# Performance work log

Hardware: AMD Instinct MI355X
Metric: run time of the kernel (lower is better)

The kernel has to match this reference:

```python
"""Hybrid bidirectional encoder trunk (DEPTH layers), applied to two request batches with shared weights.

Inputs : x_prompt (BATCH, SEQ, D_MODEL), x_sample (DEC_BATCH, DEC_SEQ, D_MODEL), stacked weights.
Outputs: (y_prompt (BATCH, SEQ, D_MODEL), y_sample (DEC_BATCH, DEC_SEQ, D_MODEL)).

Each layer (post-norm, DeepNorm residual scaling x <- LN(alpha*x + f(x))):
  half-step SwiGLU FFN (residual weight 1/2)
  token mixing: even layers = bidirectional chunkwise retention || short gated conv (parallel head groups)
                odd layers  = 2-D Fourier mixing || chunked spatial-gating MLP (parallel head groups)
  half-step SwiGLU FFN (residual weight 1/2)
"""
import jax, jax.numpy as jnp
from jax import lax


D_MODEL = 1024
BATCH = 8
SEQ = 4096
DEPTH = 2
DEC_BATCH = 4
DEC_SEQ = 4096

GROUP_DIM = 128
MIX_WIDTH = D_MODEL
RET_HEADS = 4
RET_DK = 128
RET_DV = 128
RET_WIDTH = RET_HEADS * RET_DV
RET_CHUNK = 128
ROPE_BASE = 10000.0
CONV_WIDTH = MIX_WIDTH - RET_WIDTH
CONV_K = 3
FOURIER_GROUPS = 4
FOURIER_WIDTH = FOURIER_GROUPS * GROUP_DIM
SGU_GROUPS = 4
SGU_WIDTH = SGU_GROUPS * GROUP_DIM
SGU_CHUNK = 128
D_FF = 2816
AB_IN = 4 * RET_WIDTH + 3 * CONV_WIDTH
CD_IN = FOURIER_WIDTH + 2 * SGU_WIDTH
N_EVEN = (DEPTH + 1) // 2
N_ODD = DEPTH // 2
DN_ALPHA = (2.0 * DEPTH) ** 0.25
DN_BETA = (8.0 * DEPTH) ** -0.25
LN_EPS = 1e-5


def _layer_norm(x, g, b):
    xf = x.astype(jnp.float32)
    mu = jnp.mean(xf, -1, keepdims=True)
    var = jnp.mean(jnp.square(xf - mu), -1, keepdims=True)
    y = (xf - mu) * lax.rsqrt(var + LN_EPS) * g.astype(jnp.float32) + b.astype(jnp.float32)
    return y.astype(x.dtype)


def _swiglu(x, wg, wu, wd):
    return (jax.nn.silu(x @ wg) * (x @ wu)) @ wd


def _rotary(t, cos, sin):
    t1, t2 = jnp.split(t, 2, axis=-1)
    return jnp.concatenate([t1 * cos - t2 * sin, t2 * cos + t1 * sin], axis=-1)


def _retention_one_direction(q, k, v, log_gamma, include_diag):
    bsz, s, h, dk = q.shape
    dv = v.shape[-1]
    c = RET_CHUNK
    n = s // c

    def chunks(t):
        return t.reshape(bsz, n, c, h, t.shape[-1]).transpose(1, 0, 3, 2, 4)

    idx = jnp.arange(c, dtype=jnp.float32)
    diff = idx[:, None] - idx[None, :]
    mask = (diff >= 0) if include_diag else (diff > 0)
    intra = jnp.where(mask, jnp.exp(log_gamma[:, None, None] * jnp.maximum(diff, 0.0)), 0.0)
    q_decay = jnp.exp(log_gamma[:, None] * (idx + 1.0))[..., None]
    k_decay = jnp.exp(log_gamma[:, None] * (c - 1.0 - idx))[..., None]
    chunk_decay = jnp.exp(log_gamma * c)[:, None, None]

    def step(state, qkv):
        qc, kc, vc = qkv
        scores = jnp.einsum('bhid,bhjd->bhij', qc, kc) * intra
        out = (jnp.einsum('bhij,bhjv->bhiv', scores, vc)
               + jnp.einsum('bhid,bhdv->bhiv', qc * q_decay, state))
        state = state * chunk_decay + jnp.einsum('bhjd,bhjv->bhdv', kc * k_decay, vc)
        return state, out

    state0 = jnp.zeros((bsz, h, dk, dv), jnp.float32)
    _, out = lax.scan(step, state0, (chunks(q), chunks(k), chunks(v)))
    return out.transpose(1, 0, 3, 2, 4).reshape(bsz, s, h, dv)


def _mixer_retention_conv(x, w_in, w_out, decay_fwd, decay_bwd, conv_w):
    bsz, s, _ = x.shape
    proj = x @ w_in
    q, k, v, g, gate_b, gate_c, hc = jnp.split(
        proj, [RET_WIDTH, 2 * RET_WIDTH, 3 * RET_WIDTH, 4 * RET_WIDTH,
               4 * RET_WIDTH + CONV_WIDTH, 4 * RET_WIDTH + 2 * CONV_WIDTH], axis=-1)
    pos = jnp.arange(s, dtype=jnp.float32)
    inv_freq = ROPE_BASE ** (-jnp.arange(0, RET_DK, 2, dtype=jnp.float32) / RET_DK)
    ang = pos[:, None] * inv_freq[None, :]
    cos = jnp.cos(ang)[:, None, :]
    sin = jnp.sin(ang)[:, None, :]
    qh = _rotary(q.reshape(bsz, s, RET_HEADS, RET_DK).astype(jnp.float32), cos, sin)
    kh = _rotary(k.reshape(bsz, s, RET_HEADS, RET_DK).astype(jnp.float32), cos, sin) * (RET_DK ** -0.5)
    vh = v.reshape(bsz, s, RET_HEADS, RET_DV).astype(jnp.float32)
    lg_f = jax.nn.log_sigmoid(decay_fwd.astype(jnp.float32))
    lg_b = jax.nn.log_sigmoid(decay_bwd.astype(jnp.float32))
    o_fwd = _retention_one_direction(qh, kh, vh, lg_f, True)
    o_bwd = jnp.flip(_retention_one_direction(jnp.flip(qh, 1), jnp.flip(kh, 1), jnp.flip(vh, 1), lg_b, False), 1)
    o = o_fwd + o_bwd
    mu = jnp.mean(o, -1, keepdims=True)
    var = jnp.mean(jnp.square(o - mu), -1, keepdims=True)
    o = ((o - mu) * lax.rsqrt(var + LN_EPS)).reshape(bsz, s, RET_WIDTH).astype(x.dtype)
    ret_out = jax.nn.silu(g) * o
    z = gate_c * hc
    zp = jnp.pad(z, ((0, 0), (1, 1), (0, 0)))
    conv = conv_w[0] * zp[:, :-2] + conv_w[1] * zp[:, 1:-1] + conv_w[2] * zp[:, 2:]
    conv_out = gate_b * conv
    return jnp.concatenate([ret_out, conv_out], axis=-1) @ w_out


def _mixer_fourier_sgu(x, w_in, w_out, sgu_ln_g, sgu_ln_b, sgu_w, sgu_b):
    bsz, s, _ = x.shape
    proj = x @ w_in
    f_in, u, v = jnp.split(proj, [FOURIER_WIDTH, FOURIER_WIDTH + SGU_WIDTH], axis=-1)
    f = f_in.reshape(bsz, s, FOURIER_GROUPS, GROUP_DIM).astype(jnp.float32)
    f_out = jnp.real(jnp.fft.fft2(f, axes=(1, 3), norm='ortho')).reshape(bsz, s, FOURIER_WIDTH).astype(x.dtype)
    u = jax.nn.gelu(u)
    v = _layer_norm(jax.nn.gelu(v), sgu_ln_g, sgu_ln_b)
    vc = v.reshape(bsz, s // SGU_CHUNK, SGU_CHUNK, SGU_GROUPS, GROUP_DIM)
    sg = jnp.einsum('gij,bnjgc->bnigc', sgu_w, vc) + sgu_b.T[:, :, None]
    d_out = u * sg.reshape(bsz, s, SGU_WIDTH)
    return jnp.concatenate([f_out, d_out], axis=-1) @ w_out


def _trunk(x, ffn_w_gate, ffn_w_up, ffn_w_down, ln_g, ln_b, ab_w_in, ab_w_out, ret_decay_fwd,
           ret_decay_bwd, conv_w, cd_w_in, cd_w_out, sgu_ln_g, sgu_ln_b, sgu_w, sgu_b):
    for layer in range(DEPTH):
        ffn1 = _swiglu(x, ffn_w_gate[layer, 0], ffn_w_up[layer, 0], ffn_w_down[layer, 0])
        x = _layer_norm(DN_ALPHA * x + 0.5 * ffn1, ln_g[layer, 0], ln_b[layer, 0])
        i = layer // 2
        if layer % 2 == 0:
            mix = _mixer_retention_conv(x, ab_w_in[i], ab_w_out[i], ret_decay_fwd[i], ret_decay_bwd[i], conv_w[i])
        else:
            mix = _mixer_fourier_sgu(x, cd_w_in[i], cd_w_out[i], sgu_ln_g[i], sgu_ln_b[i], sgu_w[i], sgu_b[i])
        x = _layer_norm(DN_ALPHA * x + mix, ln_g[layer, 1], ln_b[layer, 1])
        ffn2 = _swiglu(x, ffn_w_gate[layer, 1], ffn_w_up[layer, 1], ffn_w_down[layer, 1])
        x = _layer_norm(DN_ALPHA * x + 0.5 * ffn2, ln_g[layer, 2], ln_b[layer, 2])
    return x


def setup_inputs(seed: int = 0) -> dict:
    key = jax.random.key(seed)
    ks = jax.random.split(key, 20)
    f32 = jnp.float32
    nrm = lambda k, shape, scale: jax.random.normal(k, shape, f32) * scale
    heads = jnp.arange(RET_HEADS, dtype=f32)
    decay_base = jnp.log(2.0 ** (5.0 + heads) - 1.0)
    return {
        'x_prompt': nrm(ks[0], (BATCH, SEQ, D_MODEL), 1.0),
        'x_sample': nrm(ks[1], (DEC_BATCH, DEC_SEQ, D_MODEL), 1.0),
        'ffn_w_gate': nrm(ks[2], (DEPTH, 2, D_MODEL, D_FF), D_MODEL ** -0.5),
        'ffn_w_up': nrm(ks[3], (DEPTH, 2, D_MODEL, D_FF), D_MODEL ** -0.5),
        'ffn_w_down': nrm(ks[4], (DEPTH, 2, D_FF, D_MODEL), DN_BETA * D_FF ** -0.5),
        'ln_g': 1.0 + nrm(ks[5], (DEPTH, 3, D_MODEL), 0.02),
        'ln_b': nrm(ks[6], (DEPTH, 3, D_MODEL), 0.02),
        'ab_w_in': nrm(ks[7], (N_EVEN, D_MODEL, AB_IN), D_MODEL ** -0.5),
        'ab_w_out': nrm(ks[8], (N_EVEN, MIX_WIDTH, D_MODEL), DN_BETA * MIX_WIDTH ** -0.5),
        'ret_decay_fwd': decay_base[None, :] + nrm(ks[9], (N_EVEN, RET_HEADS), 0.1),
        'ret_decay_bwd': decay_base[None, :] + nrm(ks[10], (N_EVEN, RET_HEADS), 0.1),
        'conv_w': nrm(ks[11], (N_EVEN, CONV_K, CONV_WIDTH), CONV_K ** -0.5),
        'cd_w_in': nrm(ks[12], (N_ODD, D_MODEL, CD_IN), D_MODEL ** -0.5),
        'cd_w_out': nrm(ks[13], (N_ODD, MIX_WIDTH, D_MODEL), DN_BETA * MIX_WIDTH ** -0.5),
        'sgu_ln_g': 1.0 + nrm(ks[14], (N_ODD, SGU_WIDTH), 0.02),
        'sgu_ln_b': nrm(ks[15], (N_ODD, SGU_WIDTH), 0.02),
        'sgu_w': nrm(ks[16], (N_ODD, SGU_GROUPS, SGU_CHUNK, SGU_CHUNK), SGU_CHUNK ** -0.5),
        'sgu_b': 1.0 + nrm(ks[17], (N_ODD, SGU_GROUPS, SGU_CHUNK), 0.02),
    }


def reference(x_prompt, x_sample, ffn_w_gate, ffn_w_up, ffn_w_down, ln_g, ln_b, ab_w_in, ab_w_out,
              ret_decay_fwd, ret_decay_bwd, conv_w, cd_w_in, cd_w_out, sgu_ln_g, sgu_ln_b, sgu_w, sgu_b):
    y_prompt = _trunk(x_prompt, ffn_w_gate, ffn_w_up, ffn_w_down, ln_g, ln_b, ab_w_in, ab_w_out,
                      ret_decay_fwd, ret_decay_bwd, conv_w, cd_w_in, cd_w_out, sgu_ln_g, sgu_ln_b, sgu_w, sgu_b)
    y_sample = _trunk(x_sample, ffn_w_gate, ffn_w_up, ffn_w_down, ln_g, ln_b, ab_w_in, ab_w_out,
                      ret_decay_fwd, ret_decay_bwd, conv_w, cd_w_in, cd_w_out, sgu_ln_g, sgu_ln_b, sgu_w, sgu_b)
    return (y_prompt, y_sample)
```

## Files before the change

### kernel.hip

```cpp
#include <hip/hip_runtime.h>
#include <hip/hip_cooperative_groups.h>
#include <cstdio>
#include <cstdint>
namespace cg = cooperative_groups;


#define DI __device__ __forceinline__
#define LAS __attribute__((address_space(3)))
typedef unsigned short bf16_t;
typedef short bf16x8 __attribute__((ext_vector_type(8)));
typedef short s16x4 __attribute__((ext_vector_type(4)));
typedef float f32x4 __attribute__((ext_vector_type(4)));
typedef float f32x2 __attribute__((ext_vector_type(2)));
typedef unsigned u32x4 __attribute__((ext_vector_type(4)));
typedef unsigned u32x2 __attribute__((ext_vector_type(2)));

constexpr int T = 49152, TP = 32768, D = 1024, FF = 2816, SEQ = 4096;
constexpr int ABN = 3584;
constexpr int SLAB = 16384;
constexpr float DN_ALPHA = 1.41421356237309515f;
constexpr float LN_EPS = 1e-5f;
constexpr float KSCALE = 0.08838834764831845f;
constexpr float FSCALE = 0.0013810679320049757f;
constexpr int VTS = 17424;
// ... 516 lines not shown
#pragma unroll
            for (int q = 0; q < 4; ++q) { const size_t e = e0 + q * NT; if (e < NV) { u32x4 o; o.x = pk2(a[q][0], a[q][1]); o.y = pk2(a[q][2], a[q][3]); o.z = pk2(b[q][0], b[q][1]); o.w = pk2(b[q][2], b[q][3]);
                *(u32x4*)(xb + e * 8) = o; } }
        }
    }
    {
        bf16_t* dft = (bf16_t*)(ws + WS_DFT);
        for (size_t e = gtid; e < (size_t)4096 * 512; e += NT) {
            const int r = (int)(e >> 9), s0 = (int)(e & 511) * 8, k = r & 2047; float v[8];
#pragma unroll
            for (int j = 0; j < 8; ++j) { const int m = (k * (s0 + j)) & 4095; v[j] = ctab[r < 2048 ? m : ((m - 1024) & 4095)]; }
            u32x4 o; o.x = pk2(v[0], v[1]); o.y = pk2(v[2], v[3]); o.z = pk2(v[4], v[5]); o.w = pk2(v[6], v[7]);
            *(u32x4*)(dft + (size_t)r * 4096 + s0) = o;
        }
    }
    {
        float* rc = (float*)(ws + WS_ROPE); float* rs = rc + 4096 * 64;
        for (size_t e = gtid; e < (size_t)4096 * 64; e += NT) {
            const int pos = (int)(e >> 6), i = (int)(e & 63);
            const float invf = exp2f(-(float)i * 0.2076205059304601f);
            const float ang = (float)pos * invf;
            const float nn = rintf(ang * 0.15915494309189535f);
            float r = fmaf(-nn, 6.2831854820251465f, ang); r = fmaf(-nn, -1.7484555e-7f, r);
            const float a = r * 0.3183098861837907f;
            rc[e] = cospif(a); rs[e] = sinpif(a);
        }
    }
    __syncthreads();
    {
        bf16_t* wf1 = (bf16_t*)(ws + WS_WF1); const float* W = p.in(I_CDI);
        LAS float* Wl = (LAS float*)lds;
        LAS f32x2* tw2 = (LAS f32x2*)(lds + 8320);
        if (tid < 128) tw2[tid] = (f32x2){ctab[tid * 32], ctab[(tid * 32 - 1024) & 4095]};
        for (int item = blockIdx.x; item < 256; item += G) {
            const int g = item & 3, d0 = (item >> 2) * 16;
            { const int dd = tid >> 5, c4 = tid & 31; const f32x4 w = *(const f32x4*)(W + (size_t)(d0 + dd) * 1536 + g * 128 + 4 * c4);
              Wl[dd * 129 + 4 * c4] = w[0]; Wl[dd * 129 + 4 * c4 + 1] = w[1]; Wl[dd * 129 + 4 * c4 + 2] = w[2]; Wl[dd * 129 + 4 * c4 + 3] = w[3]; }
            __syncthreads();
            const int dd = tid & 15, lb = tid >> 4;
            for (int k = 0; k < 3; ++k) {
                if (k == 2 && lb != 0) break;
                const int l = k == 2 ? 64 : lb + 32 * k; float ac = 0.f, as = 0.f; int m = 0;
#pragma unroll 8
                for (int c = 0; c < 128; ++c) { const f32x2 t = tw2[m]; const float w = Wl[dd * 129 + c]; ac += w * t[0]; as += w * t[1]; m = (m + l) & 127; }
                bf16_t* o = wf1 + (size_t)(g * 128) * 1024 + d0 + dd;
                o[(size_t)l * 1024] = f2bf(ac); o[(size_t)(512 + l) * 1024] = f2bf(-as);
                if (l > 0 && l < 64) { o[(size_t)(128 - l) * 1024] = f2bf(ac); o[(size_t)(512 + 128 - l) * 1024] = f2bf(as); }
            }
            __syncthreads();
        }
    }
    {
        bf16_t* sw = (bf16_t*)(ws + WS_SGUW);
        for (size_t e = gtid; e < (size_t)65536; e += NT) sw[e] = f2bf(p.in(I_SW)[e]);
    }
}

DI void phase_ln(float* x, bf16_t* xb, const float* g, const float* b, bool final_f32, int nrows = T) {
    int tid_ = threadIdx.x; asm volatile("" : "+v"(tid_));
    const int tid = tid_, lane = tid & 63, wave = tid >> 6;
    f32x4 g4[4], b4[4];
#pragma unroll
    for (int j = 0; j < 4; ++j) { g4[j] = ((const f32x4*)g)[lane + 64 * j]; b4[j] = ((const f32x4*)b)[lane + 64 * j]; }
    const int NW = gridDim.x * 8;
    for (int row0 = blockIdx.x * 8 + wave; row0 < nrows; row0 += 2 * NW) {
        const int row1 = row0 + NW; const bool has1 = row1 < nrows;
        f32x4* xr0 = (f32x4*)(x + (size_t)row0 * D) + lane; f32x4* xr1 = (f32x4*)(x + (size_t)(has1 ? row1 : row0) * D) + lane;
        f32x4 v[4], w[4]; float s = 0.f, s1 = 0.f;
#pragma unroll
        for (int j = 0; j < 4; ++j) { v[j] = xr0[64 * j]; w[j] = xr1[64 * j]; }
#pragma unroll
        for (int j = 0; j < 4; ++j) { s += (v[j][0] + v[j][1]) + (v[j][2] + v[j][3]); s1 += (w[j][0] + w[j][1]) + (w[j][2] + w[j][3]); }
#pragma unroll
        for (int o = 1; o < 64; o <<= 1) { s += __shfl_xor(s, o); s1 += __shfl_xor(s1, o); }
        const float mean = s * (1.0f / D), mean1 = s1 * (1.0f / D); float q = 0.f, q1 = 0.f;
#pragma unroll
        for (int j = 0; j < 4; ++j) { v[j] = v[j] - mean; q += (v[j][0] * v[j][0] + v[j][1] * v[j][1]) + (v[j][2] * v[j][2] + v[j][3] * v[j][3]);
            w[j] = w[j] - mean1; q1 += (w[j][0] * w[j][0] + w[j][1] * w[j][1]) + (w[j][2] * w[j][2] + w[j][3] * w[j][3]); }
#pragma unroll
        for (int o = 1; o < 64; o <<= 1) { q += __shfl_xor(q, o); q1 += __shfl_xor(q1, o); }
        const float rstd = 1.0f / sqrtf(q * (1.0f / D) + LN_EPS), rstd1 = 1.0f / sqrtf(q1 * (1.0f / D) + LN_EPS);
        u32x2* o8 = (u32x2*)(xb + (size_t)row0 * D) + lane; u32x2* o81 = (u32x2*)(xb + (size_t)row1 * D) + lane;
#pragma unroll
        for (int j = 0; j < 4; ++j) { const f32x4 y = v[j] * rstd * g4[j] + b4[j];
            if (final_f32) xr0[64 * j] = y; else { u32x2 t; t.x = pk2(y[0], y[1]); t.y = pk2(y[2], y[3]); o8[64 * j] = t; } }
        if (has1) {
#pragma unroll
            for (int j = 0; j < 4; ++j) { const f32x4 y = w[j] * rstd1 * g4[j] + b4[j];
                if (final_f32) xr1[64 * j] = y; else { u32x2 t; t.x = pk2(y[0], y[1]); t.y = pk2(y[2], y[3]); o81[64 * j] = t; } }
        }
    }
}

DI float log_sigmoid_f(float x) { return -log1pf(expf(-x)); }
constexpr int LP = 136;

template <bool TRANSPOSED>
DI void load_k_rot(const bf16_t* pj, int h, int n, const float* rc, const float* rs, LAS bf16_t* dst, int tid) {
#pragma unroll
    for (int it = 0; it < 2; ++it) {
        const int idx = tid + 512 * it; const int j = TRANSPOSED ? (idx & 127) : (idx >> 3), c8 = TRANSPOSED ? (idx >> 7) : (idx & 7);
        const bf16_t* kp = pj + (size_t)j * ABN + 512 + h * 128 + 8 * c8;
        const u32x4 k1 = *(const u32x4*)kp, k2 = *(const u32x4*)(kp + 64);
        const int pos = n * 128 + j; const float* cp = rc + pos * 64 + 8 * c8; const float* sp = rs + pos * 64 + 8 * c8;
        const f32x4 ca = *(const f32x4*)cp, cb = *(const f32x4*)(cp + 4), sa = *(const f32x4*)sp, sb = *(const f32x4*)(sp + 4);
        float o1[8], o2[8];
#pragma unroll
        for (int e = 0; e < 8; ++e) {
            const unsigned w1 = k1[e >> 1], w2 = k2[e >> 1]; const float t1 = (e & 1) ? bfhi(w1) : bflo(w1), t2 = (e & 1) ? bfhi(w2) : bflo(w2);
            const float c = e < 4 ? ca[e & 3] : cb[e & 3], s = e < 4 ? sa[e & 3] : sb[e & 3];
            o1[e] = (t1 * c - t2 * s) * KSCALE; o2[e] = (t2 * c + t1 * s) * KSCALE;
        }
        if (TRANSPOSED) {
#pragma unroll
            for (int e = 0; e < 8; ++e) { dst[(8 * c8 + e) * LP + j] = f2bf(o1[e]); dst[(64 + 8 * c8 + e) * LP + j] = f2bf(o2[e]); }
        } else {
            u32x4 a, b; a.x = pk2(o1[0], o1[1]); a.y = pk2(o1[2], o1[3]); a.z = pk2(o1[4], o1[5]); a.w = pk2(o1[6], o1[7]);
            b.x = pk2(o2[0], o2[1]); b.y = pk2(o2[2], o2[3]); b.z = pk2(o2[4], o2[5]); b.w = pk2(o2[6], o2[7]);
            *(LAS u32x4*)(dst + j * LP + 8 * c8) = a; *(LAS u32x4*)(dst + j * LP + 64 + 8 * c8) = b;
        }
    }
}
DI void load_tile_T(const bf16_t* src, int ld, LAS bf16_t* VT, int tid) {
#pragma unroll
    for (int it = 0; it < 4; ++it) {
        const int idx = tid + 512 * it, j = idx & 127, c = idx >> 7;
        const u32x4 v = *(const u32x4*)(src + (size_t)j * ld + 8 * c);
#pragma unroll
        for (int e = 0; e < 8; ++e) { const unsigned w = v[e >> 1]; VT[(8 * c + e) * LP + j] = (bf16_t)((e & 1) ? (w >> 16) : (w & 0xffffu)); }
    }
}

DI void tr_read8(unsigned addr, u32x2 (&r)[8]) {
    asm volatile("ds_read_b64_tr_b16 %0, %8\n\tds_read_b64_tr_b16 %1, %8 offset:1088\n\tds_read_b64_tr_b16 %2, %8 offset:8704\n\tds_read_b64_tr_b16 %3, %8 offset:9792\n\t"
                 "ds_read_b64_tr_b16 %4, %8 offset:17408\n\tds_read_b64_tr_b16 %5, %8 offset:18496\n\tds_read_b64_tr_b16 %6, %8 offset:26112\n\tds_read_b64_tr_b16 %7, %8 offset:27200\n\ts_waitcnt lgkmcnt(0)"
                 : "=&v"(r[0]), "=&v"(r[1]), "=&v"(r[2]), "=&v"(r[3]), "=&v"(r[4]), "=&v"(r[5]), "=&v"(r[6]), "=&v"(r[7]) : "v"(addr) : "memory");
}
DI void tr_read8b(unsigned addr, u32x2 (&r)[8]) {
    asm volatile("ds_read_b64_tr_b16 %0, %8\n\tds_read_b64_tr_b16 %1, %8 offset:4352\n\tds_read_b64_tr_b16 %2, %8 offset:8704\n\tds_read_b64_tr_b16 %3, %8 offset:13056\n\t"
                 "ds_read_b64_tr_b16 %4, %8 offset:17408\n\tds_read_b64_tr_b16 %5, %8 offset:21760\n\tds_read_b64_tr_b16 %6, %8 offset:26112\n\tds_read_b64_tr_b16 %7, %8 offset:30464\n\ts_waitcnt lgkmcnt(0)"
                 : "=&v"(r[0]), "=&v"(r[1]), "=&v"(r[2]), "=&v"(r[3]), "=&v"(r[4]), "=&v"(r[5]), "=&v"(r[6]), "=&v"(r[7]) : "v"(addr) : "memory");
}
static_assert(LP * 2 * 16 == 4352, "tr_read8b offsets assume the 136-element pitch");
static_assert(LP * 2 * 4 == 1088 && LP * 2 * 32 == 8704, "tr_read8 offsets assume the 136-element pitch");
DI void load_tile_rm(const bf16_t* src, int ld, LAS bf16_t* Vs, int tid) {
#pragma unroll
    for (int it = 0; it < 4; ++it) { const int idx = tid + 512 * it, j = idx >> 4, c = idx & 15; *(LAS u32x4*)(Vs + j * LP + 8 * c) = *(const u32x4*)(src + (size_t)j * ld + 8 * c); }
}

DI void phase_r1(const Ctx& p, LAS unsigned char* lds, int sl) {
    int tid_ = threadIdx.x; asm volatile("" : "+v"(tid_));
    const int tid = tid_, lane = tid & 63, wave = tid >> 6, l15 = lane & 15, quad = lane >> 4;
    unsigned char* ws = p.wsp();
    const bf16_t* PJ = (const bf16_t*)(ws + WS_S + S_PJ); float* KV = (float*)(ws + WS_S + S_KV);
    const float* rc = (const float*)(ws + WS_ROPE); const float* rs = rc + 4096 * 64;
    LAS bf16_t* KT = (LAS bf16_t*)lds; LAS bf16_t* VT = KT + 128 * LP;
    for (int u = blockIdx.x; u < 512; u += gridDim.x) {
        const int bl = u >> 7, n = (u >> 2) & 31, h = u & 3;
        const bf16_t* pj = PJ + (size_t)(bl * 4096 + n * 128) * ABN;
        load_k_rot<false>(pj, h, n, rc, rs, KT, tid);
        load_tile_rm(pj + 1024 + h * 128, ABN, VT, tid);
        __syncthreads();
        const float l2f = log_sigmoid_f(p.in(I_DF)[h]) * 1.4426950408889634f, l2b = log_sigmoid_f(p.in(I_DB)[h]) * 1.4426950408889634f;
        const unsigned trl = (unsigned)(((8 * quad + (l15 >> 2)) * LP + 4 * (l15 & 3)) * 2);
        bf16x8 Af[4], Ab[4];
        const float rF = exp2f(-l2f), rB = exp2f(l2b);
        {
            u32x2 vr[8]; tr_read8((unsigned)(128 * LP * 2) + trl + (unsigned)(16 * wave * 2), vr);
#pragma unroll
            for (int js = 0; js < 4; ++js) {
                const u32x4 raw = {vr[2 * js][0], vr[2 * js][1], vr[2 * js + 1][0], vr[2 * js + 1][1]};
                const int j0 = 32 * js + quad * 8;
                float kf = exp2f(l2f * (float)(127 - j0)), kb = exp2f(l2b * (float)j0);
                u32x4 pf, pb;
#pragma unroll
                for (int e2 = 0; e2 < 4; ++e2) { const float f0 = bflo(raw[e2]), f1 = bfhi(raw[e2]);
                    const float kf1 = kf * rF, kb1 = kb * rB;
                    pf[e2] = pk2(f0 * kf, f1 * kf1); pb[e2] = pk2(f0 * kb, f1 * kb1);
                    kf = kf1 * rF; kb = kb1 * rB; }
                Af[js] = __builtin_bit_cast(bf16x8, pf); Ab[js] = __builtin_bit_cast(bf16x8, pb);
            }
        }
        f32x4 accf[8], accb[8];
#pragma unroll
        for (int dt = 0; dt < 8; ++dt) { accf[dt] = (f32x4){0.f, 0.f, 0.f, 0.f}; accb[dt] = (f32x4){0.f, 0.f, 0.f, 0.f}; }
#pragma unroll
        for (int dt = 0; dt < 8; ++dt) {
            u32x2 kr[8]; tr_read8(trl + (unsigned)(16 * dt * 2), kr);
#pragma unroll
            for (int js = 0; js < 4; ++js) {
                const u32x4 kw = {kr[2 * js][0], kr[2 * js][1], kr[2 * js + 1][0], kr[2 * js + 1][1]};
                const bf16x8 kb = __builtin_bit_cast(bf16x8, kw);
                accf[dt] = MFMA16(kb, Af[js], accf[dt]); accb[dt] = MFMA16(kb, Ab[js], accb[dt]);
            }
        }
        float* kvf = KV + (size_t)(u * 2) * 16384 + (16 * wave + l15) * 128 + quad * 4; float* kvb = kvf + 16384;
#pragma unroll
        for (int dt = 0; dt < 8; ++dt) { *(f32x4*)(kvf + 16 * dt) = accf[dt]; *(f32x4*)(kvb + 16 * dt) = accb[dt]; }
        __syncthreads();
    }
    {
        bf16_t* MX = (bf16_t*)p.out(); const float* cw = p.in(I_CW);
        const size_t gtid = (size_t)blockIdx.x * 512 + tid, NT = (size_t)gridDim.x * 512;
        for (size_t e0 = gtid; e0 < (size_t)SLAB * 64; e0 += 2 * NT) {
            u32x4 gb[2], gc[2], hc[2], gcl[2], hcl[2], gcr[2], hcr[2]; int tt[2], chh[2]; bool ok[2];
#pragma unroll
            for (int q = 0; q < 2; ++q) {
                const size_t e = e0 + q * NT; ok[q] = e < (size_t)SLAB * 64; const size_t ee = ok[q] ? e : e0;
                const int t = (int)(ee >> 6), ch = (int)(ee & 63) * 8, pos = t & 4095; tt[q] = t; chh[q] = ch;
                const bf16_t* r0 = PJ + (size_t)t * ABN;
                gb[q] = *(const u32x4*)(r0 + 2048 + ch); gc[q] = *(const u32x4*)(r0 + 2560 + ch); hc[q] = *(const u32x4*)(r0 + 3072 + ch);
                gcl[q] = (u32x4){0u, 0u, 0u, 0u}; hcl[q] = gcl[q]; gcr[q] = gcl[q]; hcr[q] = gcl[q];
                if (pos > 0) { gcl[q] = *(const u32x4*)(r0 - ABN + 2560 + ch); hcl[q] = *(const u32x4*)(r0 - ABN + 3072 + ch); }
                if (pos < 4095) { gcr[q] = *(const u32x4*)(r0 + ABN + 2560 + ch); hcr[q] = *(const u32x4*)(r0 + ABN + 3072 + ch); }
            }
#pragma unroll
            for (int q = 0; q < 2; ++q) {
                if (!ok[q]) continue;
                const int ch = chh[q]; float o[8];
#pragma unroll
                for (int jj = 0; jj < 8; ++jj) {
                    const int qq = jj >> 1; const bool hi = jj & 1;
                    const float zl = (hi ? bfhi(gcl[q][qq]) : bflo(gcl[q][qq])) * (hi ? bfhi(hcl[q][qq]) : bflo(hcl[q][qq]));
                    const float z0 = (hi ? bfhi(gc[q][qq]) : bflo(gc[q][qq])) * (hi ? bfhi(hc[q][qq]) : bflo(hc[q][qq]));
                    const float zr = (hi ? bfhi(gcr[q][qq]) : bflo(gcr[q][qq])) * (hi ? bfhi(hcr[q][qq]) : bflo(hcr[q][qq]));
                    const float cv = cw[ch + jj] * zl + cw[512 + ch + jj] * z0 + cw[1024 + ch + jj] * zr;
                    o[jj] = (hi ? bfhi(gb[q][qq]) : bflo(gb[q][qq])) * cv;
                }
                u32x4 w; w.x = pk2(o[0], o[1]); w.y = pk2(o[2], o[3]); w.z = pk2(o[4], o[5]); w.w = pk2(o[6], o[7]);
                *(u32x4*)(MX + (size_t)(sl * SLAB + tt[q]) * D + 512 + ch) = w;
            }
        }
    }
}

DI void phase_r2(const Ctx& p) {
    unsigned char* ws = p.wsp();
    const float* KV = (const float*)(ws + WS_S + S_KV); bf16_t* ST = (bf16_t*)(ws + WS_S + S_ST);
    int tid_ = threadIdx.x; asm volatile("" : "+v"(tid_));
    const size_t gtid = (size_t)blockIdx.x * 512 + tid_, NT = (size_t)gridDim.x * 512;
    for (size_t e = gtid; e < 131072; e += NT) {
        const int dir = (int)(e >> 16), bh = (int)(e >> 12) & 15, bl = bh >> 2, h = bh & 3, q4 = (int)(e & 4095);
        const float lg = log_sigmoid_f(dir ? p.in(I_DB)[h] : p.in(I_DF)[h]); const float cd = expf(128.0f * lg);
        f32x4 st = {0.f, 0.f, 0.f, 0.f};
        for (int s8 = 0; s8 < 32; s8 += 8) {
            f32x4 kv[8]; size_t off[8];
#pragma unroll
            for (int j = 0; j < 8; ++j) { const int step = s8 + j, n = dir ? 31 - step : step; const int u = (bl * 32 + n) * 4 + h; off[j] = (size_t)(u * 2 + dir) * 16384 + q4 * 4; kv[j] = *(const f32x4*)(KV + off[j]); }
#pragma unroll
            for (int j = 0; j < 8; ++j) { u32x2 w; w.x = pk2(st[0], st[1]); w.y = pk2(st[2], st[3]); *(u32x2*)(ST + off[j]) = w; st = st * cd + kv[j]; }
        }
    }
}

DI void phase_r3(const Ctx& p, LAS unsigned char* lds, int sl) {
    int tid_ = threadIdx.x; asm volatile("" : "+v"(tid_));
    const int tid = tid_, lane = tid & 63, wave = tid >> 6, l15 = lane & 15, quad = lane >> 4;
    unsigned char* ws = p.wsp();
    const bf16_t* PJ = (const bf16_t*)(ws + WS_S + S_PJ); const bf16_t* ST = (const bf16_t*)(ws + WS_S + S_ST);
    bf16_t* MX = (bf16_t*)p.out();
    const float* rc = (const float*)(ws + WS_ROPE); const float* rs = rc + 4096 * 64;
    LAS bf16_t* Ks = (LAS bf16_t*)lds; LAS bf16_t* VT = Ks + 128 * LP; LAS bf16_t* SFl = VT + 128 * LP; LAS bf16_t* SBl = SFl + 128 * LP;
    LAS float* DT = (LAS float*)(lds + LDS_LNS);
    for (int u = blockIdx.x; u < 512; u += gridDim.x) {
        const int bl = u >> 7, n = (u >> 2) & 31, h = u & 3;
        const int rowbase = bl * 4096 + n * 128;
        const bf16_t* pj = PJ + (size_t)rowbase * ABN;
        const bf16_t* stf = ST + (size_t)(u * 2) * 16384; const bf16_t* stb = stf + 16384;
        {
            u32x4 sv[8];
#pragma unroll
            for (int it = 0; it < 4; ++it) { const int idx = tid + 512 * it; sv[it] = *(const u32x4*)(stf + (idx >> 4) * 128 + (idx & 15) * 8); sv[4 + it] = *(const u32x4*)(stb + (idx >> 4) * 128 + (idx & 15) * 8); }
            load_k_rot<false>(pj, h, n, rc, rs, Ks, tid);
            load_tile_rm(pj + 1024 + h * 128, ABN, VT, tid);
#pragma unroll
            for (int it = 0; it < 4; ++it) { const int idx = tid + 512 * it; *(LAS u32x4*)(SFl + (idx >> 4) * LP + (idx & 15) * 8) = sv[it]; *(LAS u32x4*)(SBl + (idx >> 4) * LP + (idx & 15) * 8) = sv[4 + it]; }
        }
        const float l2f = log_sigmoid_f(p.in(I_DF)[h]) * 1.4426950408889634f, l2b = log_sigmoid_f(p.in(I_DB)[h]) * 1.4426950408889634f;
        if (tid < 256) DT[tid] = exp2f((tid < 128 ? l2f : l2b) * (float)(tid & 127));
        const int ii = 16 * wave + l15;
        bf16x8 Qa[4];
        {
            const bf16_t* qrow = pj + (size_t)ii * ABN + h * 128; const int pos = n * 128 + ii;
#pragma unroll
            for (int ks = 0; ks < 2; ++ks) {
                const int d0 = 32 * ks + quad * 8;
                const u32x4 q1 = *(const u32x4*)(qrow + d0), q2 = *(const u32x4*)(qrow + 64 + d0);
                const float* cp = rc + pos * 64 + d0; const float* sp = rs + pos * 64 + d0;
                const f32x4 ca = *(const f32x4*)cp, cb = *(const f32x4*)(cp + 4), sa = *(const f32x4*)sp, sb = *(const f32x4*)(sp + 4);
                u32x4 p1, p2;
#pragma unroll
                for (int e2 = 0; e2 < 4; ++e2) {
                    const float a1 = bflo(q1[e2]), b1 = bfhi(q1[e2]), a2 = bflo(q2[e2]), b2 = bfhi(q2[e2]);
                    const float c0 = e2 < 2 ? ca[2 * e2] : cb[2 * e2 - 4], c1 = e2 < 2 ? ca[2 * e2 + 1] : cb[2 * e2 - 3], s0 = e2 < 2 ? sa[2 * e2] : sb[2 * e2 - 4], s1 = e2 < 2 ? sa[2 * e2 + 1] : sb[2 * e2 - 3];
                    p1[e2] = pk2(a1 * c0 - a2 * s0, b1 * c1 - b2 * s1); p2[e2] = pk2(a2 * c0 + a1 * s0, b2 * c1 + b1 * s1);
                }
                Qa[ks] = __builtin_bit_cast(bf16x8, p1); Qa[ks + 2] = __builtin_bit_cast(bf16x8, p2);
            }
        }
        __syncthreads();
        bf16x8 Pb[4];
#pragma unroll
        for (int t = 0; t < 4; ++t) {
            f32x4 s0 = {0.f, 0.f, 0.f, 0.f}, s1 = {0.f, 0.f, 0.f, 0.f};
#pragma unroll
            for (int ks = 0; ks < 4; ++ks) {
                const bf16x8 k0 = *(const LAS bf16x8*)(Ks + (32 * t + l15) * LP + 32 * ks + quad * 8);
                const bf16x8 k1 = *(const LAS bf16x8*)(Ks + (32 * t + 16 + l15) * LP + 32 * ks + quad * 8);
                s0 = MFMA16(k0, Qa[ks], s0); s1 = MFMA16(k1, Qa[ks], s1);
            }
            float pm0[4], pm1[4];
#pragma unroll
            for (int r = 0; r < 4; ++r) {
                const int j0 = 32 * t + quad * 4 + r, j1 = j0 + 16; const int d0 = ii - j0, d1 = ii - j1;
                const float m0 = DT[d0 >= 0 ? d0 : 128 - d0], m1 = DT[d1 >= 0 ? d1 : 128 - d1];
                pm0[r] = s0[r] * m0; pm1[r] = s1[r] * m1;
            }
            { u32x4 pp; pp[0] = pk2(pm0[0], pm0[1]); pp[1] = pk2(pm0[2], pm0[3]); pp[2] = pk2(pm1[0], pm1[1]); pp[3] = pk2(pm1[2], pm1[3]); Pb[t] = __builtin_bit_cast(bf16x8, pp); }
        }
        const float rf = exp2f(l2f * (float)(ii + 1)), rb = exp2f(l2b * (float)(128 - ii));
        f32x4 O[8];
#pragma unroll
        for (int vt = 0; vt < 8; ++vt) {
            f32x4 aF = {0.f, 0.f, 0.f, 0.f}, aB = {0.f, 0.f, 0.f, 0.f};
#pragma unroll
            for (int ks = 0; ks < 4; ++ks) {
                const bf16x8 sf = *(const LAS bf16x8*)(SFl + (16 * vt + l15) * LP + 32 * ks + quad * 8);
                const bf16x8 sb = *(const LAS bf16x8*)(SBl + (16 * vt + l15) * LP + 32 * ks + quad * 8);
                aF = MFMA16(sf, Qa[ks], aF); aB = MFMA16(sb, Qa[ks], aB);
            }
            f32x4 o = aF * rf + aB * rb;
            {
                u32x2 vr[8]; tr_read8b((unsigned)(128 * LP * 2) + (unsigned)(((4 * quad + (l15 >> 2)) * LP + 4 * (l15 & 3)) * 2) + (unsigned)(16 * vt * 2), vr);
#pragma unroll
                for (int t = 0; t < 4; ++t) {
                    const u32x4 aw = {vr[2 * t][0], vr[2 * t][1], vr[2 * t + 1][0], vr[2 * t + 1][1]};
                    o = MFMA16(__builtin_bit_cast(bf16x8, aw), Pb[t], o);
                }
            }
            O[vt] = o;
        }
        float s = 0.f;
#pragma unroll
        for (int vt = 0; vt < 8; ++vt) s += (O[vt][0] + O[vt][1]) + (O[vt][2] + O[vt][3]);
        s += __shfl_xor(s, 16); s += __shfl_xor(s, 32);
        const float mean = s * (1.0f / 128.0f); float q = 0.f;
#pragma unroll
        for (int vt = 0; vt < 8; ++vt) { O[vt] = O[vt] - mean; q += (O[vt][0] * O[vt][0] + O[vt][1] * O[vt][1]) + (O[vt][2] * O[vt][2] + O[vt][3] * O[vt][3]); }
        q += __shfl_xor(q, 16); q += __shfl_xor(q, 32);
        const float rstd = 1.0f / sqrtf(q * (1.0f / 128.0f) + LN_EPS);
        const bf16_t* grow = pj + (size_t)ii * ABN + 1536 + h * 128 + quad * 4;
        bf16_t* orow = MX + (size_t)(sl * SLAB + rowbase + ii) * D + h * 128 + quad * 4;
        u32x2 gwv[8];
#pragma unroll
        for (int vt = 0; vt < 8; ++vt) gwv[vt] = *(const u32x2*)(grow + 16 * vt);
#pragma unroll
        for (int vt = 0; vt < 8; ++vt) {
            const u32x2 gw = gwv[vt];
            const float g0 = bflo(gw.x), g1 = bfhi(gw.x), g2 = bflo(gw.y), g3 = bfhi(gw.y);
            const f32x4 y = O[vt] * rstd;
            u32x2 w; w.x = pk2(pg8::silu_f(g0) * y[0], pg8::silu_f(g1) * y[1]); w.y = pk2(pg8::silu_f(g2) * y[2], pg8::silu_f(g3) * y[3]);
            *(u32x2*)(orow + 16 * vt) = w;
        }
        __syncthreads();
    }
}

DI void phase_sgu(const Ctx& p, LAS unsigned char* lds, int c0, int cG, int uend) {
    int tid_ = threadIdx.x; asm volatile("" : "+v"(tid_));
    const int tid = tid_, lane = tid & 63, wave = tid >> 6, l15 = lane & 15, quad = lane >> 4;
    unsigned char* ws = p.wsp();
    const bf16_t* UV = (const bf16_t*)(ws + WS_S + S_UV); const bf16_t* SW = (const bf16_t*)(ws + WS_SGUW);
    bf16_t* MX = (bf16_t*)p.out();
    LAS bf16_t* VT = (LAS bf16_t*)lds;
    const int j = tid >> 2, part = tid & 3, ii = 16 * wave + l15;
    const unsigned trl = (unsigned)(((8 * quad + (l15 >> 2)) * LP + 4 * (l15 & 3)) * 2);
    for (int u = c0; u < uend; u += cG) {
        const int tok0 = u * 128;
        const bf16_t* vp = UV + (size_t)(tok0 + j) * D + 512 + part * 128;
        u32x4 v[16];
#pragma unroll
        for (int c = 0; c < 16; ++c) v[c] = *(const u32x4*)(vp + 8 * c);
        float s = 0.f, q = 0.f;
#pragma unroll
        for (int c = 0; c < 16; ++c)
#pragma unroll
            for (int e = 0; e < 4; ++e) { const float a = bflo(v[c][e]), b = bfhi(v[c][e]); s += a + b; q += a * a + b * b; }
        s += __shfl_xor(s, 1); s += __shfl_xor(s, 2); q += __shfl_xor(q, 1); q += __shfl_xor(q, 2);
        const float mean = s * (1.0f / 512.0f); const float rstd = 1.0f / sqrtf(fmaxf(q * (1.0f / 512.0f) - mean * mean, 0.f) + LN_EPS);
        {
            LAS bf16_t* vs = VT + part * VTS + j * LP;
#pragma unroll
            for (int c = 0; c < 16; ++c) {
                u32x4 o;
#pragma unroll
                for (int e2 = 0; e2 < 4; ++e2) o[e2] = pk2((bflo(v[c][e2]) - mean) * rstd, (bfhi(v[c][e2]) - mean) * rstd);
                *(LAS u32x4*)(vs + 8 * c) = o;
            }
        }
        bf16x8 Wb[4][4];
#pragma unroll
        for (int g = 0; g < 4; ++g)
#pragma unroll
            for (int js = 0; js < 4; ++js) Wb[g][js] = *(const bf16x8*)(SW + (size_t)(g * 128 + ii) * 128 + 32 * js + quad * 8);
        __syncthreads();
#pragma unroll
        for (int g = 0; g < 4; ++g) {
            float rsw = 0.f;
#pragma unroll
            for (int js = 0; js < 4; ++js)
#pragma unroll
                for (int e = 0; e < 8; ++e) rsw += bf2f((unsigned short)Wb[g][js][e]);
            rsw += __shfl_xor(rsw, 16); rsw += __shfl_xor(rsw, 32);
            const float bias = p.in(I_SB)[g * 128 + ii];
            const float* lg = p.in(I_SLG) + g * 128 + quad * 4; const float* lb = p.in(I_SLB) + g * 128 + quad * 4;
            const bf16_t* urow = UV + (size_t)(tok0 + ii) * D + g * 128 + quad * 4;
            bf16_t* orow = MX + (size_t)(tok0 + ii) * D + 512 + g * 128 + quad * 4;
#pragma unroll
            for (int hf = 0; hf < 2; ++hf) {
                u32x2 uwv[4]; f32x4 gvv[4], bvv[4];
#pragma unroll
                for (int q = 0; q < 4; ++q) { const int ct = 4 * hf + q; uwv[q] = *(const u32x2*)(urow + 16 * ct); gvv[q] = *(const f32x4*)(lg + 16 * ct); bvv[q] = *(const f32x4*)(lb + 16 * ct); }
#pragma unroll
                for (int q = 0; q < 4; ++q) {
                    const int ct = 4 * hf + q;
                    const u32x2 uw = uwv[q];
                    const f32x4 gv = gvv[q], bv = bvv[q];
                    f32x4 acc = {0.f, 0.f, 0.f, 0.f};
                    u32x2 vr[8]; tr_read8((unsigned)(g * VTS * 2) + trl + (unsigned)(16 * ct * 2), vr);
#pragma unroll
                    for (int js = 0; js < 4; ++js) { const u32x4 aw = {vr[2 * js][0], vr[2 * js][1], vr[2 * js + 1][0], vr[2 * js + 1][1]}; acc = MFMA16(__builtin_bit_cast(bf16x8, aw), Wb[g][js], acc); }
                    const f32x4 sg = acc * gv + bv * rsw + bias;
                    u32x2 w; w.x = pk2(bflo(uw.x) * sg[0], bfhi(uw.x) * sg[1]); w.y = pk2(bflo(uw.y) * sg[2], bfhi(uw.y) * sg[3]);
                    *(u32x2*)(orow + 16 * ct) = w;
                }
            }
        }
        __syncthreads();
    }
}

DI void run_phase(const Ctx& p, LAS unsigned char* lds, int ph) {
    unsigned char* ws = p.wsp();
    int G = gridDim.x, c = blockIdx.x; asm volatile("" : "+s"(G), "+s"(c));
    bf16_t* XB = (bf16_t*)(ws + WS_XB);
    StaticOrder S;
    int ffn = -1, sub = 0;
    if (ph >= 1 && ph <= 3) { ffn = 0; sub = ph - 1; }
    else if (ph >= 18 && ph <= 20) { ffn = 1; sub = ph - 18; }
    else if (ph >= 21 && ph <= 23) { ffn = 2; sub = ph - 21; }
    else if (ph >= 28 && ph <= 30) { ffn = 3; sub = ph - 28; }
    if (ph == 0) { phase_prep(p, lds); return; }
    if (ffn >= 0) {
        const int lnidx = (ffn == 0) ? 0 : (ffn == 1) ? 2 : (ffn == 2) ? 3 : 5;
        if (sub == 0) {
            Gemm g{XB, (const bf16_t*)(ws + WS_WGU + ffn * SZ_WGU), T, 5632, 1024, 1024, 1024}; S.init(g.M, g.N, G, c);
            pg8::EpiSwiglu E{(bf16_t*)(ws + WS_S + S_H)}; pg8::gemm_phase(lds, g, S, E);
        } else if (sub == 1) {
            Gemm g{(const bf16_t*)(ws + WS_S + S_H), (const bf16_t*)(ws + WS_WD + ffn * SZ_WD), T, 1024, FF, FF, FF}; S.init(g.M, g.N, G, c, 1);
            unsigned long long* st = (unsigned long long*)(ws + WS_LNS); const unsigned cn = (unsigned)lnidx + 1u;
            const float* gm = p.in(I_LNG) + lnidx * D; const float* bt = p.in(I_LNB) + lnidx * D;
            if (ffn == 0) { pg8::EpiLn<0> E{p.in(I_XP), p.in(I_XS), XB, 0.5f, gm, bt, st, cn, lds}; pg8::gemm_phase(lds, g, S, E); }
            else if (ffn == 3) { pg8::EpiLn<2> E{XB, XB, p.out(), 0.5f, gm, bt, st, cn, lds}; pg8::gemm_phase(lds, g, S, E); }
            else { pg8::EpiLn<1> E{XB, XB, XB, 0.5f, gm, bt, st, cn, lds}; pg8::gemm_phase(lds, g, S, E); }
        }
        return;
    }
    if (ph >= 4 && ph <= 15) {
        const int sl = (ph - 4) >> 2, k = (ph - 4) & 3;
        if (k == 0) { Gemm g{XB + (size_t)sl * SLAB * D, (const bf16_t*)(ws + WS_WABI), SLAB, ABN, 1024, 1024, 1024}; S.init(g.M, g.N, G, c);
            pg8::EpiBf16<0> E{(bf16_t*)(ws + WS_S + S_PJ), ABN}; pg8::gemm_phase(lds, g, S, E); }
        else if (k == 1) phase_r1(p, lds, sl);
        else if (k == 2) phase_r2(p);
        else phase_r3(p, lds, sl);
        return;
    }
    if (ph == 16 || ph == 26) {
        Gemm g{(const bf16_t*)p.out(), (const bf16_t*)(ws + (ph == 16 ? WS_WABO : WS_WCDO)), T, 1024, 1024, 1024, 1024}; S.init(g.M, g.N, G, c, 1);
        const int lnidx = ph == 16 ? 1 : 4;
        pg8::EpiLn<1> E{XB, XB, XB, 1.0f, p.in(I_LNG) + lnidx * D, p.in(I_LNB) + lnidx * D, (unsigned long long*)(ws + WS_LNS), (unsigned)lnidx + 1u, lds}; pg8::gemm_phase(lds, g, S, E); return;
    }
    if (ph == 24) {
        { Gemm g{(const bf16_t*)(ws + WS_WF1), XB, 1024, T, 1024, 1024, 1024}; S.init(g.M, g.N, G, c); pg8::EpiF1 E{(bf16_t*)(ws + WS_S + S_GT)}; pg8::gemm_phase(lds, g, S, E); }
        { Gemm g{XB, (const bf16_t*)(ws + WS_WUV), T, 1024, 1024, 1024, 1024}; S.init(g.M, g.N, G, c); pg8::EpiBf16<1> E{(bf16_t*)(ws + WS_S + S_UV), 1024}; pg8::gemm_phase(lds, g, S, E); }
        return;
    }
    if (ph == 25) {
        {   Gemm g{(const bf16_t*)(ws + WS_DFT), (const bf16_t*)(ws + WS_S + S_GT), 4096, 6144, 4096, 4096, 8192};
            pg8::F2Order FO{G, c}; pg8::EpiF2 E{(bf16_t*)p.out(), (float*)(ws + WS_S + S_F2P) + (size_t)c * 65536}; pg8::gemm_phase(lds, g, FO, E); }
        if (G == 256) { if (c >= 192) phase_sgu(p, lds, c - 192, 64, 384); }
        else phase_sgu(p, lds, c, G, 384);
        const int c0 = c, cG = G;
        if (c0 >= 0) {
            int tq = threadIdx.x; asm volatile("" : "+v"(tq)); const int lane = tq & 63, wave = tq >> 6; const bf16_t* GT = (const bf16_t*)(ws + WS_S + S_GT); bf16_t* MX = (bf16_t*)p.out();
            for (int col = c0 * 8 + wave; col < 6144; col += cG * 8) {
                const u32x4* gp = (const u32x4*)(GT + (size_t)col * 8192) + lane; float sacc = 0.f;
#pragma unroll
                for (int j = 0; j < 8; ++j) { const u32x4 v = gp[64 * j];
#pragma unroll
                    for (int e = 0; e < 4; ++e) sacc += bflo(v[e]) - bfhi(v[e]); }
#pragma unroll
                for (int o = 1; o < 64; o <<= 1) sacc += __shfl_xor(sacc, o);
                if (lane == 0) MX[(size_t)((col >> 9) * 4096 + 2048) * 1024 + (col & 511)] = f2bf(sacc * FSCALE);
            }
        }
        return;
    }
}

__global__ void __launch_bounds__(512, 2) fwd_megakernel(Params p) {
    extern __shared__ __attribute__((aligned(16))) unsigned char lds_raw[];
    LAS unsigned char* lds = (LAS unsigned char*)lds_raw;
    cg::grid_group grid = cg::this_grid();
    Ctx C; C.tab = (LAS unsigned long long*)(lds + LDS_MISC);
    volatile LAS unsigned* xst = (volatile LAS unsigned*)(lds + LDS_MISC + 512);
    if (threadIdx.x == 0) {
#pragma unroll
        for (int i = 0; i < 18; ++i) C.tab[i] = (unsigned long long)p.in[i];
        C.tab[18] = (unsigned long long)p.out; C.tab[19] = (unsigned long long)p.ws;
        xst[0] = 0u; xst[1] = 0u; xst[2] = 0u;
    }
    __syncthreads();
    xcd_barrier_post((unsigned*)(p.ws + WS_BAR), xst);
    const int ph_hi = p.ph_hi;
    for (int ph = p.ph_lo; ph < ph_hi; ++ph) {
        if (ph == 3 || ph == 17 || ph == 20 || ph == 23 || ph == 27 || ph == 30) continue;
        run_phase(C, lds, ph);
        if (ph + 1 < ph_hi) {
            if (ph_hi < 0) grid.sync();
            else xcd_barrier((unsigned*)(C.wsp() + WS_BAR), xst);
        }
    }
}

extern "C" void kernel_launch(void* const* d_in, const int* in_sizes, int n_in, void* d_out, int out_size, void* d_ws, size_t ws_size, hipStream_t stream) {
    static int grid_blocks = 0;
    if (grid_blocks == 0) {
        if (n_in != 18 || out_size != T * D || ws_size < WS_END) { fprintf(stderr, "kernel_launch: unexpected shapes (n_in %d out %d ws %zu need %zu)\n", n_in, out_size, ws_size, (size_t)WS_END); grid_blocks = -1; return; }
        int dev = 0, cus = 0, per_cu = 0;
        hipGetDevice(&dev);
        hipDeviceGetAttribute(&cus, hipDeviceAttributeMultiprocessorCount, dev);
        if (hipFuncSetAttribute((const void*)fwd_megakernel, hipFuncAttributeMaxDynamicSharedMemorySize, LDS_BYTES) != hipSuccess) { fprintf(stderr, "kernel_launch: hipFuncSetAttribute failed\n"); grid_blocks = -1; return; }
        hipOccupancyMaxActiveBlocksPerMultiprocessor(&per_cu, (const void*)fwd_megakernel, 512, LDS_BYTES);
        if (per_cu < 1) { fprintf(stderr, "kernel_launch: occupancy query says %d blocks per CU\n", per_cu); per_cu = 1; }
        grid_blocks = cus;
        if (cus != 256) fprintf(stderr, "kernel_launch: built for 256 CUs (the fused LayerNorm epilogues pair workgroups by round); this device reports %d\n", cus);
    }
    if (grid_blocks < 0) return;
    if (hipMemsetAsync((char*)d_ws + WS_BAR, 0, ZERO_BYTES, stream) != hipSuccess || hipMemsetAsync((char*)d_ws + WS_LNS, 0, ZERO2_BYTES, stream) != hipSuccess) { fprintf(stderr, "kernel_launch: memset failed\n"); return; }
    Params p{};
    for (int i = 0; i < 18; ++i) p.in[i] = (const float*)d_in[i];
    p.out = (float*)d_out; p.ws = (unsigned char*)d_ws;
    p.ph_lo = 0; p.ph_hi = NPHASE;
    void* args[] = {&p};
    hipError_t e = hipLaunchCooperativeKernel((const void*)fwd_megakernel, dim3(grid_blocks), dim3(512), args, LDS_BYTES, stream);
    if (e != hipSuccess) fprintf(stderr, "cooperative launch failed: %s (grid %d)\n", hipGetErrorString(e), grid_blocks);
}
```

Baseline: 4.818 ms.

## Store retention KV chunk states in bf16 and restructure SGU LDS layout

The per-chunk KV state matrices written by phase_r1 and read by phase_r2 are now stored as bf16 instead of fp32, halving that intermediate's global traffic at some precision cost in the scan. In the SGU phase, the normalized values are written transposed into LDS with scalar stores, replacing the row-major stores plus transposing ds_read_b64_tr reads with plain vector LDS reads. Weight loads are hoisted earlier and all eight output-column loads are batched. The scalar transposed LDS writes may raise bank conflicts and instruction count.

```diff
diff --git a/kernel.hip b/kernel.hip
--- a/kernel.hip
+++ b/kernel.hip
@@ -692,7 +692,7 @@
     int tid_ = threadIdx.x; asm volatile("" : "+v"(tid_));
     const int tid = tid_, lane = tid & 63, wave = tid >> 6, l15 = lane & 15, quad = lane >> 4;
     unsigned char* ws = p.wsp();
-    const bf16_t* PJ = (const bf16_t*)(ws + WS_S + S_PJ); float* KV = (float*)(ws + WS_S + S_KV);
+    const bf16_t* PJ = (const bf16_t*)(ws + WS_S + S_PJ); bf16_t* KV = (bf16_t*)(ws + WS_S + S_KV);
     const float* rc = (const float*)(ws + WS_ROPE); const float* rs = rc + 4096 * 64;
     LAS bf16_t* KT = (LAS bf16_t*)lds; LAS bf16_t* VT = KT + 128 * LP;
     for (int u = blockIdx.x; u < 512; u += gridDim.x) {
@@ -734,9 +734,10 @@
                 accf[dt] = MFMA16(kb, Af[js], accf[dt]); accb[dt] = MFMA16(kb, Ab[js], accb[dt]);
             }
         }
-        float* kvf = KV + (size_t)(u * 2) * 16384 + (16 * wave + l15) * 128 + quad * 4; float* kvb = kvf + 16384;
-#pragma unroll
-        for (int dt = 0; dt < 8; ++dt) { *(f32x4*)(kvf + 16 * dt) = accf[dt]; *(f32x4*)(kvb + 16 * dt) = accb[dt]; }
+        bf16_t* kvf = KV + (size_t)(u * 2) * 16384 + (16 * wave + l15) * 128 + quad * 4; bf16_t* kvb = kvf + 16384;
+#pragma unroll
+        for (int dt = 0; dt < 8; ++dt) { u32x2 wf, wb; wf.x = pk2(accf[dt][0], accf[dt][1]); wf.y = pk2(accf[dt][2], accf[dt][3]); wb.x = pk2(accb[dt][0], accb[dt][1]); wb.y = pk2(accb[dt][2], accb[dt][3]);
+            *(u32x2*)(kvf + 16 * dt) = wf; *(u32x2*)(kvb + 16 * dt) = wb; }
         __syncthreads();
     }
     {
@@ -776,7 +777,7 @@
 
 DI void phase_r2(const Ctx& p) {
     unsigned char* ws = p.wsp();
-    const float* KV = (const float*)(ws + WS_S + S_KV); bf16_t* ST = (bf16_t*)(ws + WS_S + S_ST);
+    const bf16_t* KV = (const bf16_t*)(ws + WS_S + S_KV); bf16_t* ST = (bf16_t*)(ws + WS_S + S_ST);
     int tid_ = threadIdx.x; asm volatile("" : "+v"(tid_));
     const size_t gtid = (size_t)blockIdx.x * 512 + tid_, NT = (size_t)gridDim.x * 512;
     for (size_t e = gtid; e < 131072; e += NT) {
@@ -786,7 +787,7 @@
         for (int s8 = 0; s8 < 32; s8 += 8) {
             f32x4 kv[8]; size_t off[8];
 #pragma unroll
-            for (int j = 0; j < 8; ++j) { const int step = s8 + j, n = dir ? 31 - step : step; const int u = (bl * 32 + n) * 4 + h; off[j] = (size_t)(u * 2 + dir) * 16384 + q4 * 4; kv[j] = *(const f32x4*)(KV + off[j]); }
+            for (int j = 0; j < 8; ++j) { const int step = s8 + j, n = dir ? 31 - step : step; const int u = (bl * 32 + n) * 4 + h; off[j] = (size_t)(u * 2 + dir) * 16384 + q4 * 4; { const u32x2 w = *(const u32x2*)(KV + off[j]); kv[j] = (f32x4){bflo(w.x), bfhi(w.x), bflo(w.y), bfhi(w.y)}; } }
 #pragma unroll
             for (int j = 0; j < 8; ++j) { u32x2 w; w.x = pk2(st[0], st[1]); w.y = pk2(st[2], st[3]); *(u32x2*)(ST + off[j]) = w; st = st * cd + kv[j]; }
         }
@@ -914,13 +915,17 @@
     bf16_t* MX = (bf16_t*)p.out();
     LAS bf16_t* VT = (LAS bf16_t*)lds;
     const int j = tid >> 2, part = tid & 3, ii = 16 * wave + l15;
-    const unsigned trl = (unsigned)(((8 * quad + (l15 >> 2)) * LP + 4 * (l15 & 3)) * 2);
     for (int u = c0; u < uend; u += cG) {
         const int tok0 = u * 128;
         const bf16_t* vp = UV + (size_t)(tok0 + j) * D + 512 + part * 128;
         u32x4 v[16];
 #pragma unroll
         for (int c = 0; c < 16; ++c) v[c] = *(const u32x4*)(vp + 8 * c);
+        bf16x8 Wb[4][4];
+#pragma unroll
+        for (int g = 0; g < 4; ++g)
+#pragma unroll
+            for (int js = 0; js < 4; ++js) Wb[g][js] = *(const bf16x8*)(SW + (size_t)(g * 128 + ii) * 128 + 32 * js + quad * 8);
         float s = 0.f, q = 0.f;
 #pragma unroll
         for (int c = 0; c < 16; ++c)
@@ -929,20 +934,12 @@
         s += __shfl_xor(s, 1); s += __shfl_xor(s, 2); q += __shfl_xor(q, 1); q += __shfl_xor(q, 2);
         const float mean = s * (1.0f / 512.0f); const float rstd = 1.0f / sqrtf(fmaxf(q * (1.0f / 512.0f) - mean * mean, 0.f) + LN_EPS);
         {
-            LAS bf16_t* vs = VT + part * VTS + j * LP;
-#pragma unroll
-            for (int c = 0; c < 16; ++c) {
-                u32x4 o;
-#pragma unroll
-                for (int e2 = 0; e2 < 4; ++e2) o[e2] = pk2((bflo(v[c][e2]) - mean) * rstd, (bfhi(v[c][e2]) - mean) * rstd);
-                *(LAS u32x4*)(vs + 8 * c) = o;
-            }
-        }
-        bf16x8 Wb[4][4];
-#pragma unroll
-        for (int g = 0; g < 4; ++g)
-#pragma unroll
-            for (int js = 0; js < 4; ++js) Wb[g][js] = *(const bf16x8*)(SW + (size_t)(g * 128 + ii) * 128 + 32 * js + quad * 8);
+            LAS bf16_t* vt = VT + part * VTS + j;
+#pragma unroll
+            for (int c = 0; c < 16; ++c)
+#pragma unroll
+                for (int e = 0; e < 8; ++e) { const unsigned w = v[c][e >> 1]; const float x = (e & 1) ? bfhi(w) : bflo(w); vt[(8 * c + e) * LP] = f2bf((x - mean) * rstd); }
+        }
         __syncthreads();
 #pragma unroll
         for (int g = 0; g < 4; ++g) {
@@ -956,24 +953,19 @@
             const float* lg = p.in(I_SLG) + g * 128 + quad * 4; const float* lb = p.in(I_SLB) + g * 128 + quad * 4;
             const bf16_t* urow = UV + (size_t)(tok0 + ii) * D + g * 128 + quad * 4;
             bf16_t* orow = MX + (size_t)(tok0 + ii) * D + 512 + g * 128 + quad * 4;
-#pragma unroll
-            for (int hf = 0; hf < 2; ++hf) {
-                u32x2 uwv[4]; f32x4 gvv[4], bvv[4];
-#pragma unroll
-                for (int q = 0; q < 4; ++q) { const int ct = 4 * hf + q; uwv[q] = *(const u32x2*)(urow + 16 * ct); gvv[q] = *(const f32x4*)(lg + 16 * ct); bvv[q] = *(const f32x4*)(lb + 16 * ct); }
-#pragma unroll
-                for (int q = 0; q < 4; ++q) {
-                    const int ct = 4 * hf + q;
-                    const u32x2 uw = uwv[q];
-                    const f32x4 gv = gvv[q], bv = bvv[q];
-                    f32x4 acc = {0.f, 0.f, 0.f, 0.f};
-                    u32x2 vr[8]; tr_read8((unsigned)(g * VTS * 2) + trl + (unsigned)(16 * ct * 2), vr);
-#pragma unroll
-                    for (int js = 0; js < 4; ++js) { const u32x4 aw = {vr[2 * js][0], vr[2 * js][1], vr[2 * js + 1][0], vr[2 * js + 1][1]}; acc = MFMA16(__builtin_bit_cast(bf16x8, aw), Wb[g][js], acc); }
-                    const f32x4 sg = acc * gv + bv * rsw + bias;
-                    u32x2 w; w.x = pk2(bflo(uw.x) * sg[0], bfhi(uw.x) * sg[1]); w.y = pk2(bflo(uw.y) * sg[2], bfhi(uw.y) * sg[3]);
-                    *(u32x2*)(orow + 16 * ct) = w;
-                }
+            u32x2 uwv[8]; f32x4 gvv[8], bvv[8];
+#pragma unroll
+            for (int ct = 0; ct < 8; ++ct) { uwv[ct] = *(const u32x2*)(urow + 16 * ct); gvv[ct] = *(const f32x4*)(lg + 16 * ct); bvv[ct] = *(const f32x4*)(lb + 16 * ct); }
+#pragma unroll
+            for (int ct = 0; ct < 8; ++ct) {
+                const u32x2 uw = uwv[ct];
+                const f32x4 gv = gvv[ct], bv = bvv[ct];
+                f32x4 acc = {0.f, 0.f, 0.f, 0.f};
+#pragma unroll
+                for (int js = 0; js < 4; ++js) { const bf16x8 a = *(const LAS bf16x8*)(VT + g * VTS + (16 * ct + l15) * LP + 32 * js + quad * 8); acc = MFMA16(a, Wb[g][js], acc); }
+                const f32x4 sg = acc * gv + bv * rsw + bias;
+                u32x2 w; w.x = pk2(bflo(uw.x) * sg[0], bfhi(uw.x) * sg[1]); w.y = pk2(bflo(uw.y) * sg[2], bfhi(uw.y) * sg[3]);
+                *(u32x2*)(orow + 16 * ct) = w;
             }
         }
         __syncthreads();
```

Measured after the change: 4.750 ms (median of 2 runs). Within noise of the previous version (-1.4%).
